# Optimization experiments

Measured on AMD Instinct MI355X. Metric: run time of the kernel, lower is better.

## Reference

```python
"""Hybrid bidirectional encoder trunk (DEPTH layers) applied to two request batches with shared weights.

Per layer (pre-RMSNorm, plain residual adds):
  x <- x + 1/2 * SwiGLU_1(RMSNorm(x))                      (macaron half-step FFN)
  h  = RMSNorm(x)
  [q | k | v | x_rnn | y_rnn | g_attn | g_rnn] = h @ w_in   (single combined input projection)
  attn = banded windowed GQA (|i-j| <= 128) + per-head sink logit + shared T5 relative bias
  rnn  = (RG-LRU_fwd(conv(x_rnn)) + RG-LRU_bwd(conv(x_rnn))) * gelu(y_rnn)
  x <- x + (sigmoid(g_attn) * attn @ w_br_attn + sigmoid(g_rnn) * rnn @ w_br_rnn) @ w_out
  x <- x + 1/2 * SwiGLU_2(RMSNorm(x))
Final RMSNorm.

Inputs:  x_prompt (BATCH, SEQ, D_MODEL), x_sample (DEC_BATCH, DEC_SEQ, D_MODEL), weights stacked over DEPTH.
Outputs: (y_prompt (BATCH, SEQ, D_MODEL), y_sample (DEC_BATCH, DEC_SEQ, D_MODEL)).
"""
import math
import jax, jax.numpy as jnp
from jax import lax
import numpy as np

D_MODEL = 1024
BATCH = 2
SEQ = 8192
DEPTH = 4
DEC_BATCH = 8
DEC_SEQ = 8192

N_HEADS = 8
HEAD_DIM = 128
N_KV_HEADS = 2
GROUP = N_HEADS // N_KV_HEADS
WINDOW = 128
BLK = 128
Q_W = N_HEADS * HEAD_DIM
KV_W = N_KV_HEADS * HEAD_DIM
NUM_BUCKETS = 32
MAX_DISTANCE = 128
D_RNN = 1024
RNN_BLOCKS = 8
RNN_BW = D_RNN // RNN_BLOCKS
CONV_W = 4
CONV_LEFT = 2
LRU_C = 8.0
D_FF = 2816
IN_W = Q_W + 2 * KV_W + 2 * D_RNN + 2 * D_MODEL
SPLIT_POINTS = [Q_W, Q_W + KV_W, Q_W + 2 * KV_W, Q_W + 2 * KV_W + D_RNN,
                Q_W + 2 * KV_W + 2 * D_RNN, Q_W + 2 * KV_W + 2 * D_RNN + D_MODEL]
EPS = 1e-6
NEG_INF = -1e30


def rms_norm(x, g):
    xf = x.astype(jnp.float32)
    y = xf * lax.rsqrt(jnp.mean(xf * xf, axis=-1, keepdims=True) + EPS)
    return (y * g.astype(jnp.float32)).astype(x.dtype)


def swiglu_ffn(x, w_up, w_down):
    gate, up = jnp.split(x @ w_up, 2, axis=-1)
    return (jax.nn.silu(gate) * up) @ w_down


def t5_buckets(rel):
    n = NUM_BUCKETS // 2
    max_exact = n // 2
    ret = (rel > 0).astype(np.int32) * n
    na = np.abs(rel)
    large = max_exact + (np.log(np.maximum(na, 1) / max_exact)
                         / math.log(MAX_DISTANCE / max_exact) * (n - max_exact)).astype(np.int32)
    large = np.minimum(large, n - 1)
    return ret + np.where(na < max_exact, na, large)


def windowed_attention(q, k, v, sink, rel_table):
    B, S = q.shape[0], q.shape[1]
    nb = S // BLK
    qb = q.reshape(B, nb, BLK, N_KV_HEADS, GROUP, HEAD_DIM)

    def band(t):
        tp = jnp.pad(t, ((0, 0), (BLK, BLK), (0, 0), (0, 0))).reshape(B, nb + 2, BLK, N_KV_HEADS, HEAD_DIM)
        return jnp.concatenate([tp[:, :-2], tp[:, 1:-1], tp[:, 2:]], axis=2)

    kb, vb = band(k), band(v)
    scores = jnp.einsum('bnqkgd,bnskd->bnkgqs', qb, kb).astype(jnp.float32) * (HEAD_DIM ** -0.5)

    rel = np.arange(3 * BLK)[None, :] - BLK - np.arange(BLK)[:, None]
    bias = rel_table.astype(jnp.float32)[t5_buckets(rel)]
    bias = jnp.transpose(bias, (2, 0, 1)).reshape(N_KV_HEADS, GROUP, BLK, 3 * BLK)
    jpos = np.arange(nb)[:, None] * BLK - BLK + np.arange(3 * BLK)[None, :]
    mask = (np.abs(rel) <= WINDOW)[None] & ((jpos >= 0) & (jpos < S))[:, None, :]
    mask = mask[None, :, None, None]

    scores = jnp.where(mask, scores + bias, NEG_INF)
    s_h = sink.astype(jnp.float32).reshape(N_KV_HEADS, GROUP, 1, 1)
    m = jnp.maximum(jnp.max(scores, axis=-1, keepdims=True), s_h)
    p = jnp.exp(scores - m)
    probs = p / (jnp.sum(p, axis=-1, keepdims=True) + jnp.exp(s_h - m))
    out = jnp.einsum('bnkgqs,bnskd->bnqkgd', probs.astype(v.dtype), vb)
    return out.reshape(B, S, Q_W)


def depthwise_conv(x, w, b):
    S = x.shape[1]
    xp = jnp.pad(x, ((0, 0), (CONV_LEFT, CONV_W - 1 - CONV_LEFT), (0, 0)))
    y = b
    for tap in range(CONV_W):
        y = y + xp[:, tap:tap + S] * w[tap]
    return y


def linear_scan(a, b):
    def combine(left, right):
        a1, b1 = left
        a2, b2 = right
        return a1 * a2, a2 * b1 + b2
    _, h = lax.associative_scan(combine, (a, b), axis=1)
    return h


def rg_lru_direction(x, lam, w_a, b_a, w_x, b_x, reverse):
    B, S, _ = x.shape
    xb = x.reshape(B, S, RNN_BLOCKS, RNN_BW)
    r = jax.nn.sigmoid(jnp.einsum('bsnc,ncd->bsnd', xb, w_a.astype(jnp.float32)).reshape(B, S, D_RNN)
                       + b_a.astype(jnp.float32))
    i = jax.nn.sigmoid(jnp.einsum('bsnc,ncd->bsnd', xb, w_x.astype(jnp.float32)).reshape(B, S, D_RNN)
                       + b_x.astype(jnp.float32))
    log_a = -LRU_C * r * jax.nn.softplus(-lam.astype(jnp.float32))
    a = jnp.exp(log_a)
    b = jnp.sqrt(-jnp.expm1(2.0 * log_a)) * (i * x)
    if reverse:
        return linear_scan(a[:, ::-1], b[:, ::-1])[:, ::-1]
    return linear_scan(a, b)


def mixer(h, w_in, conv_w, conv_b, lam, w_a, b_a, w_x, b_x, sink, rel_table, w_br_attn, w_br_rnn, w_out):
    B, S, _ = h.shape
    q, k, v, xr, yr, g_attn, g_rnn = jnp.split(h @ w_in, SPLIT_POINTS, axis=-1)
    attn = windowed_attention(q.reshape(B, S, N_HEADS, HEAD_DIM),
                              k.reshape(B, S, N_KV_HEADS, HEAD_DIM),
                              v.reshape(B, S, N_KV_HEADS, HEAD_DIM), sink, rel_table)
    xc = depthwise_conv(xr, conv_w, conv_b).astype(jnp.float32)
    rec = (rg_lru_direction(xc, lam[0], w_a[0], b_a[0], w_x[0], b_x[0], False)
           + rg_lru_direction(xc, lam[1], w_a[1], b_a[1], w_x[1], b_x[1], True))
    rnn = rec.astype(h.dtype) * jax.nn.gelu(yr)
    merged = jax.nn.sigmoid(g_attn) * (attn @ w_br_attn) + jax.nn.sigmoid(g_rnn) * (rnn @ w_br_rnn)
    return merged @ w_out


def trunk(x, ffn1_norm, ffn1_w_up, ffn1_w_down, mix_norm, w_in, conv_w, conv_b, rg_lambda,
          rg_w_a, rg_b_a, rg_w_x, rg_b_x, attn_sink, rel_bias_table, w_br_attn, w_br_rnn, w_out,
          ffn2_norm, ffn2_w_up, ffn2_w_down, final_norm):
    for l in range(DEPTH):
        x = x + 0.5 * swiglu_ffn(rms_norm(x, ffn1_norm[l]), ffn1_w_up[l], ffn1_w_down[l])
        x = x + mixer(rms_norm(x, mix_norm[l]), w_in[l], conv_w[l], conv_b[l], rg_lambda[l],
                      rg_w_a[l], rg_b_a[l], rg_w_x[l], rg_b_x[l], attn_sink[l], rel_bias_table,
                      w_br_attn[l], w_br_rnn[l], w_out[l])
        x = x + 0.5 * swiglu_ffn(rms_norm(x, ffn2_norm[l]), ffn2_w_up[l], ffn2_w_down[l])
    return rms_norm(x, final_norm)


def setup_inputs(seed: int = 0) -> dict:
    key = jax.random.key(seed)
    ks = jax.random.split(key, 26)
    f32 = jnp.float32

    def nrm(k, shape, scale):
        return jax.random.normal(k, shape, f32) * scale

    def gain(k, shape):
        return 1.0 + 0.05 * jax.random.normal(k, shape, f32)

    a0 = jax.random.uniform(ks[7], (DEPTH, 2, D_RNN), f32, 0.9, 0.999)
    return {
        "x_prompt": nrm(ks[0], (BATCH, SEQ, D_MODEL), 1.0),
        "x_sample": nrm(ks[1], (DEC_BATCH, DEC_SEQ, D_MODEL), 1.0),
        "ffn1_norm": gain(ks[2], (DEPTH, D_MODEL)),
        "ffn1_w_up": nrm(ks[3], (DEPTH, D_MODEL, 2 * D_FF), D_MODEL ** -0.5),
        "ffn1_w_down": nrm(ks[4], (DEPTH, D_FF, D_MODEL), D_FF ** -0.5),
        "mix_norm": gain(ks[5], (DEPTH, D_MODEL)),
        "w_in": nrm(ks[6], (DEPTH, D_MODEL, IN_W), D_MODEL ** -0.5),
        "conv_w": nrm(ks[8], (DEPTH, CONV_W, D_RNN), CONV_W ** -0.5),
        "conv_b": nrm(ks[9], (DEPTH, D_RNN), 0.02),
        "rg_lambda": jnp.log(a0) - jnp.log1p(-a0),
        "rg_w_a": nrm(ks[10], (DEPTH, 2, RNN_BLOCKS, RNN_BW, RNN_BW), RNN_BW ** -0.5),
        "rg_b_a": nrm(ks[11], (DEPTH, 2, D_RNN), 0.02),
        "rg_w_x": nrm(ks[12], (DEPTH, 2, RNN_BLOCKS, RNN_BW, RNN_BW), RNN_BW ** -0.5),
        "rg_b_x": nrm(ks[13], (DEPTH, 2, D_RNN), 0.02),
        "attn_sink": nrm(ks[14], (DEPTH, N_HEADS), 0.5),
        "rel_bias_table": nrm(ks[15], (NUM_BUCKETS, N_HEADS), 0.5),
        "w_br_attn": nrm(ks[16], (DEPTH, Q_W, D_MODEL), Q_W ** -0.5),
        "w_br_rnn": nrm(ks[17], (DEPTH, D_RNN, D_MODEL), D_RNN ** -0.5),
        "w_out": nrm(ks[18], (DEPTH, D_MODEL, D_MODEL), D_MODEL ** -0.5),
        "ffn2_norm": gain(ks[19], (DEPTH, D_MODEL)),
        "ffn2_w_up": nrm(ks[20], (DEPTH, D_MODEL, 2 * D_FF), D_MODEL ** -0.5),
        "ffn2_w_down": nrm(ks[21], (DEPTH, D_FF, D_MODEL), D_FF ** -0.5),
        "final_norm": gain(ks[22], (D_MODEL,)),
    }


def reference(x_prompt, x_sample, ffn1_norm, ffn1_w_up, ffn1_w_down, mix_norm, w_in, conv_w, conv_b,
              rg_lambda, rg_w_a, rg_b_a, rg_w_x, rg_b_x, attn_sink, rel_bias_table, w_br_attn,
              w_br_rnn, w_out, ffn2_norm, ffn2_w_up, ffn2_w_down, final_norm):
    y_prompt = trunk(x_prompt, ffn1_norm, ffn1_w_up, ffn1_w_down, mix_norm, w_in, conv_w, conv_b,
                     rg_lambda, rg_w_a, rg_b_a, rg_w_x, rg_b_x, attn_sink, rel_bias_table, w_br_attn,
                     w_br_rnn, w_out, ffn2_norm, ffn2_w_up, ffn2_w_down, final_norm)
    y_sample = trunk(x_sample, ffn1_norm, ffn1_w_up, ffn1_w_down, mix_norm, w_in, conv_w, conv_b,
                     rg_lambda, rg_w_a, rg_b_a, rg_w_x, rg_b_x, attn_sink, rel_bias_table, w_br_attn,
                     w_br_rnn, w_out, ffn2_norm, ffn2_w_up, ffn2_w_down, final_norm)
    return (y_prompt, y_sample)
```

## Files before the change

### kernel.hip

```cpp
#include <hip/hip_runtime.h>
#include <hip/hip_cooperative_groups.h>
#include <cstdio>
#include <cstdint>
namespace cg = cooperative_groups;

#ifndef PER_PHASE_LAUNCH
#define PER_PHASE_LAUNCH 0
#endif

#ifndef PROBE_SKIP
#define PROBE_SKIP 0
#endif
#ifndef EN
#define EN 0xffff
#endif
#define LAS __attribute__((address_space(3)))
typedef unsigned short bf16_t;
typedef short bf16x8 __attribute__((ext_vector_type(8)));
typedef float f32x4 __attribute__((ext_vector_type(4)));
typedef unsigned u32x4 __attribute__((ext_vector_type(4)));
typedef unsigned u32x2 __attribute__((ext_vector_type(2)));

constexpr int D = 1024, DFF = 2816, INW = 5632, SEQ = 8192, DEPTH = 4;
constexpr int T_P = 16384, T_ALL = 81920, T_MAX = 81920, NSEQ = 10, PW = 3584;
constexpr int C_XR = 0, C_Q = 1024, C_K = 2048, C_V = 2304, C_YR = 2560;
constexpr int N_RNN_ITEMS = 160;
constexpr float LOG2E = 1.4426950408889634f;

constexpr size_t OFF_CTL = 0;
constexpr size_t OFF_BIAS = 4096;
constexpr size_t OFF_SSQ = 16384;
constexpr size_t OFF_W = OFF_SSQ + (size_t)T_MAX * 16 * 4;
constexpr size_t W_UP1 = 0;
constexpr size_t W_DN1 = W_UP1 + (size_t)INW * D * 2;
constexpr size_t W_IN = W_DN1 + (size_t)D * DFF * 2;
constexpr size_t W_BRA = W_IN + (size_t)INW * D * 2;
constexpr size_t W_BRR = W_BRA + (size_t)D * D * 2;
constexpr size_t W_OUT = W_BRR + (size_t)D * D * 2;
constexpr size_t W_UP2 = W_OUT + (size_t)D * D * 2;
constexpr size_t W_DN2 = W_UP2 + (size_t)INW * D * 2;
constexpr size_t W_RG = W_DN2 + (size_t)D * DFF * 2;
constexpr size_t W_END = W_RG + (size_t)2 * 8 * 256 * 128 * 2;
constexpr size_t OFF_XB = OFF_W + W_END;
constexpr size_t OFF_PROJ = OFF_XB + (size_t)T_MAX * D * 2;
constexpr size_t OFF_HB = OFF_PROJ + (size_t)T_MAX * PW * 2;
constexpr size_t OFF_BAR = OFF_HB + (size_t)T_MAX * D * 2;
constexpr size_t WS_NEED = OFF_BAR + 16384;
constexpr int LDS_BYTES = 132 * 1024;

enum { K_WCVT = 0, K_UP1, K_DN1, K_PROJA, K_PROJ, K_MIX1, K_MIX2, K_BRA, K_BRR, K_OUT, K_UP2, K_DN2, K_PER_LAYER };
constexpr int NPC = 1 + DEPTH * K_PER_LAYER + 1;
constexpr int NPH = NPC;

__constant__ unsigned char c_bucket[257] = {
15,15,15,15,15,15,15,15,15,15,15,15,15,15,15,15,15,15,15,15,15,15,15,15,15,15,15,15,15,15,15,15,15,15,15,15,15,15,14,14,14,14,14,14,14,14,14,14,14,14,14,14,14,14,14,14,14,14,14,14,14,14,14,14,14,13,13,13,13,13,13,13,13,13,13,13,13,13,13,13,13,13,13,12,12,12,12,12,12,12,12,12,12,12,12,12,12,11,11,11,11,11,11,11,11,11,10,10,10,10,10,10,10,9,9,9,9,8,8,8,8,7,6,5,4,3,2,1,0,17,18,19,20,21,22,23,24,24,24,24,25,25,25,25,26,26,26,26,26,26,26,27,27,27,27,27,27,27,27,27,28,28,28,28,28,28,28,28,28,28,28,28,28,28,29,29,29,29,29,29,29,29,29,29,29,29,29,29,29,29,29,29,30,30,30,30,30,30,30,30,30,30,30,30,30,30,30,30,30,30,30,30,30,30,30,30,30,30,30,31,31,31,31,31,31,31,31,31,31,31,31,31,31,31,31,31,31,31,31,31,31,31,31,31,31,31,31,31,31,31,31,31,31,31,31,31,31};

struct Params { const float* in[23]; float* out; unsigned char* ws; };
typedef const volatile __attribute__((address_space(4))) unsigned long long* kargp_t;
__device__ __forceinline__ unsigned long long KARG(int i) { kargp_t kp = (kargp_t)__builtin_amdgcn_kernarg_segment_ptr(); const unsigned long long v = kp[i];
    const unsigned lo = __builtin_amdgcn_readfirstlane((unsigned)v), hi = __builtin_amdgcn_readfirstlane((unsigned)(v >> 32)); return ((unsigned long long)hi << 32) | lo; }
__device__ __forceinline__ const float* PIN(int i) { return (const float*)KARG(i); }
__device__ __forceinline__ float* POUT() { return (float*)KARG(23); }
__device__ __forceinline__ unsigned char* PWS() { return (unsigned char*)KARG(24); }
__device__ __forceinline__ int TID() { int t = threadIdx.x; asm volatile("" : "+v"(t)); return t; }
__device__ __forceinline__ int BID() { int b = *(const volatile LAS int*)(unsigned)(LDS_BYTES - 24); return __builtin_amdgcn_readfirstlane(b); }
__device__ __forceinline__ unsigned cvt_pk_bf16(float lo, float hi) { unsigned r; asm volatile("v_cvt_pk_bf16_f32 %0, %1, %2" : "=v"(r) : "v"(lo), "v"(hi)); return r; }
__device__ __forceinline__ float bf_lo(unsigned w) { return __uint_as_float(w << 16); }
__device__ __forceinline__ float bf_hi(unsigned w) { return __uint_as_float(w & 0xffff0000u); }
__device__ __forceinline__ float bf_1(bf16_t h) { return __uint_as_float(((unsigned)h) << 16); }
__device__ __forceinline__ float fast_sigmoid(float x) { return __builtin_amdgcn_rcpf(1.0f + __expf(-x)); }
__device__ __forceinline__ float row_rs(const float* ssq, int row) {
    const f32x4* p = (const f32x4*)(ssq + (size_t)row * 16);
    const f32x4 a = p[0], b = p[1], c = p[2], d = p[3];
    const float s = (((a[0] + a[1]) + (a[2] + a[3])) + ((b[0] + b[1]) + (b[2] + b[3]))) + (((c[0] + c[1]) + (c[2] + c[3])) + ((d[0] + d[1]) + (d[2] + d[3])));
    return __builtin_amdgcn_rsqf(s * (1.0f / 1024.0f) + 1e-6f);
}


__device__ __forceinline__ float row_rs4(const float* ssq, int row, int fq) {
    const f32x4 a = *(const f32x4*)(ssq + (size_t)row * 16 + fq * 4);
    float s = (a[0] + a[1]) + (a[2] + a[3]);
    s += __shfl_xor(s, 16); s += __shfl_xor(s, 32);
    return __builtin_amdgcn_rsqf(s * (1.0f / 1024.0f) + 1e-6f);
}

#define XB_TMO      128
#define XB_XCNT(j)  (256  + 64 * (j))
#define XB_XSUB(j)  (1280 + 64 * (j))
#define XB_XGEN(j)  (2304 + 64 * (j))
#define XB_TOP      3328
#define XB_TOPGEN   3392
#define XCD_BAR_WORDS 3456
#define XB_SPIN_CAP (1u << 22)
__device__ __forceinline__ unsigned xb_ld(unsigned* p)              { return __hip_atomic_load(p, __ATOMIC_RELAXED, __HIP_MEMORY_SCOPE_AGENT); }
__device__ __forceinline__ unsigned xb_add(unsigned* p, unsigned v) { return __hip_atomic_fetch_add(p, v, __ATOMIC_RELAXED, __HIP_MEMORY_SCOPE_AGENT); }
__device__ __forceinline__ unsigned xb_xcc_id() { return (unsigned)__builtin_amdgcn_s_getreg((3 << 11) | 20) & 0xFu; }
#define XB_SPIN(cond, bar) do { unsigned _sp = 0; while (cond) { __builtin_amdgcn_s_sleep(1); \
    if ((++_sp & 255u) == 0u) { if (xb_ld(&(bar)[XB_TMO])) break; if (_sp > XB_SPIN_CAP) { atomicAdd(&(bar)[XB_TMO], 1u); break; } } } } while (0)
__device__ __forceinline__ void xcd_barrier_complete(unsigned* bar, unsigned x, unsigned& nloc, unsigned& nx) {
    const unsigned G = gridDim.x;
    unsigned sum, cnt, mine, sp = 0u;
    for (;;) {
        sum = 0u; cnt = 0u; mine = 0u;
#pragma unroll
        for (unsigned j = 0; j < 16; ++j) { const unsigned c = xb_ld(&bar[XB_XCNT(j)]); sum += c; cnt += (c > 0u) ? 1u : 0u; mine = (j == x) ? c : mine; }
        if (sum == G) break;
        __builtin_amdgcn_s_sleep(1);
        if ((++sp & 255u) == 0u) { if (xb_ld(&bar[XB_TMO])) break; if (sp > XB_SPIN_CAP) { atomicAdd(&bar[XB_TMO], 1u); break; } }
    }
    nloc = mine > 0u ? mine : 1u; nx = cnt > 0u ? cnt : 1u;
}
__device__ __forceinline__ void xcd_barrier(unsigned* bar, volatile LAS unsigned* st) {
    asm volatile("s_waitcnt vmcnt(0)" ::: "memory");
    __syncthreads();
    if (TID() == 0) {
        const unsigned x = xb_xcc_id();
        __builtin_amdgcn_s_waitcnt(0);
        unsigned nloc = st[0], nx = st[1];
// ... 7 lines not shown
            const unsigned tg = og / nx;
            if (og + 1u == (tg + 1u) * nx) xb_add(&bar[XB_TOPGEN], 1u);
            else XB_SPIN(xb_ld(&bar[XB_TOPGEN]) == tg, bar);
            __builtin_amdgcn_fence(__ATOMIC_ACQUIRE, "agent");
            xb_add(&bar[XB_XGEN(x)], 1u);
            asm volatile("s_waitcnt vmcnt(0)" ::: "memory");
        } else {
            XB_SPIN(xb_ld(&bar[XB_XGEN(x)]) == gen, bar);
            __builtin_amdgcn_fence(__ATOMIC_ACQUIRE, "agent");
            asm volatile("s_waitcnt vmcnt(0)" ::: "memory");
        }
    }
    __syncthreads();
}

__device__ __forceinline__ void sub_arrive_wait(unsigned* cnt, unsigned need, bool arrive) {
    asm volatile("s_waitcnt vmcnt(0)" ::: "memory");
    __syncthreads();
    if (TID() == 0) {
        if (arrive) { __builtin_amdgcn_fence(__ATOMIC_RELEASE, "agent"); asm volatile("s_waitcnt vmcnt(0)" ::: "memory"); (void)xb_add(cnt, 1u); }
        unsigned sp = 0u;
        while (xb_ld(cnt) < need) { __builtin_amdgcn_s_sleep(2); if (++sp > (1u << 24)) break; }
        __builtin_amdgcn_fence(__ATOMIC_ACQUIRE, "agent");
        asm volatile("s_waitcnt vmcnt(0)" ::: "memory");
    }
    __syncthreads();
}

namespace pg8 {
constexpr int BM = 256, BK = 64, HALF = 128, HTB = HALF * BK * 2, STAGE_BYTES = 8 * HTB, NXCD = 8, WGM = 8;
__device__ __forceinline__ int lds_byte(int r, int c) { const int st = (r >> 4) * 2 + (c >> 5), rr = r & 15, cc = c & 31, ob = rr * 64 + cc * 2; return st * 1024 + (ob ^ (((ob >> 9) & 1) << 5)); }
__device__ __forceinline__ void stage_rc(int b, int& R, int& C) { const int st = b / 1024, sb = b % 1024, swz = sb ^ (((sb >> 9) & 1) << 5); R = (st >> 1) * 16 + swz / 64; C = (st & 1) * 32 + (swz % 64) / 2; }
__device__ __forceinline__ int perm32(int rho) { const int n = rho >> 4, i = rho & 15; return 8 * (i >> 2) + 4 * n + (i & 3); }
struct Unit { int pm, pn; };
struct Gemm { const bf16_t* A; const bf16_t* Bt; int lda, ldb, M, N, K; };
struct StaticOrder {
    int nM, nN, nwg, G, c;
    __device__ void init(int M, int N, int G_, int c_) { nM = M / BM; nN = N / BM; nwg = nM * nN; G = G_; c = c_; }
    __device__ bool next(int i, Unit& u) const {
        const long L = (long)i * G + c; if (L >= nwg) return false;
        int wgid = (int)L; { const int q = nwg / NXCD, r = nwg % NXCD, xcd = wgid % NXCD, off = wgid / NXCD; wgid = (xcd < r ? xcd * (q + 1) : r * (q + 1) + (xcd - r) * q) + off; }
        const int nig = WGM * nN, gid = wgid / nig, fm = gid * WGM, gsz = (nM - fm) < WGM ? (nM - fm) : WGM;
        u.pm = fm + ((wgid % nig) % gsz); u.pn = (wgid % nig) / gsz; return true;
    }
};

template <class Epi, bool ALIGN_EPI = true, bool SP2 = true>
__device__ __forceinline__ void gemm_phase(LAS unsigned char* lds, const Gemm g, const Epi& E, int Gw = -1, int cw = 0) {
    const int tid = TID(), wid = __builtin_amdgcn_readfirstlane(tid >> 6), lane = tid & 63, wr = wid >> 2, wc = wid & 3, fr = lane & 15, fq = lane >> 4;
    const int K = g.K, nt = K / BK;
    StaticOrder S; if (Gw < 0) S.init(g.M, g.N, gridDim.x, BID()); else S.init(g.M, g.N, Gw, cw);
    unsigned voffA[2], voffB[2];
#pragma unroll
    for (int i = 0; i < 2; ++i) { int R, C; stage_rc(tid * 16 + i * 8192, R, C); const int Rb = Epi::PERM ? ((R & ~31) + perm32(R & 31)) : R;
        voffA[i] = (unsigned)(R * g.lda + C) * 2u; voffB[i] = (unsigned)(Rb * g.ldb + C) * 2u; }
    const size_t kstep = (size_t)(BK * 2);
    const size_t hstepA = (size_t)HALF * g.lda * 2, hstepB = (size_t)HALF * g.ldb * 2;
    const size_t tstepA = 2 * hstepA, tstepB = 2 * hstepB;
    const unsigned ldsw = (unsigned)wid * 1024u;
    const int aoff = lds_byte(wr * 64 + fr, fq * 8), boff = lds_byte(wc * 32 + fr, fq * 8);
#define PG8_SA(b, h) (((b) * 2 + (h)) * HTB)
#define PG8_SB(b, h) ((4 + (b) * 2 + (h)) * HTB)
#define PG8_STAGE(bufoff, gbase, voff) do { _Pragma("unroll") for (int _i = 0; _i < 2; ++_i) \
        __builtin_amdgcn_global_load_lds((const unsigned*)((const char*)(gbase) + (voff)[_i]), (LAS unsigned*)(lds + (bufoff) + ldsw + _i * 8192), 16, 0, 0); } while (0)
#define PG8_LDA(dst, b, h) do { _Pragma("unroll") for (int m = 0; m < 4; ++m) _Pragma("unroll") for (int k = 0; k < 2; ++k) dst[m][k] = *(const LAS bf16x8*)(lds + PG8_SA(b, h) + aoff + m * 2048 + k * 1024); } while (0)
#define PG8_LDB(dst, b, h) do { _Pragma("unroll") for (int n = 0; n < 2; ++n) _Pragma("unroll") for (int k = 0; k < 2; ++k) dst[n][k] = *(const LAS bf16x8*)(lds + PG8_SB(b, h) + boff + n * 2048 + k * 1024); } while (0)
#define PG8_MMA(ai, bj, At, Bt) do { __builtin_amdgcn_s_setprio(1); _Pragma("unroll") for (int m = 0; m < 4; ++m) _Pragma("unroll") for (int n = 0; n < 2; ++n) _Pragma("unroll") for (int k = 0; k < 2; ++k) \
        acc[ai][bj][m][n] = __builtin_amdgcn_mfma_f32_16x16x32_bf16(Bt[n][k], At[m][k], acc[ai][bj][m][n], 0, 0, 0); __builtin_amdgcn_s_setprio(0); } while (0)
#define PG8_WAIT_V(n) asm volatile("s_waitcnt vmcnt(" #n ")" ::: "memory")
#define PG8_WAIT_L(n) asm volatile("s_waitcnt lgkmcnt(" #n ")" ::: "memory")
#define PG8_BAR __builtin_amdgcn_s_barrier()
#define PG8_SCHED __builtin_amdgcn_sched_barrier(0)
    Unit cur, nxt; int ui = 0;
    if (!S.next(0, cur)) return;
    f32x4 acc[2][2][4][2];
#pragma unroll
    for (int a = 0; a < 2; ++a)
#pragma unroll
        for (int b = 0; b < 2; ++b)
#pragma unroll
            for (int m = 0; m < 4; ++m)
#pragma unroll
                for (int n = 0; n < 2; ++n) acc[a][b][m][n] = (f32x4){0.f, 0.f, 0.f, 0.f};
    bf16x8 At[4][2], B0[2][2], B1[2][2];
    const char* cA = (const char*)g.A + (size_t)cur.pm * tstepA; const char* cB = (const char*)g.Bt + (size_t)cur.pn * tstepB;
    if constexpr (SP2) {
        PG8_STAGE(PG8_SB(0, 0), cB, voffB); PG8_STAGE(PG8_SB(0, 1), cB + hstepB, voffB); PG8_STAGE(PG8_SA(0, 0), cA, voffA); PG8_STAGE(PG8_SA(0, 1), cA + hstepA, voffA);
        if (wr == 1) PG8_BAR;
        PG8_WAIT_V(2); PG8_BAR;
        PG8_STAGE(PG8_SB(1, 0), cB + kstep, voffB); PG8_STAGE(PG8_SA(1, 0), cA + kstep, voffA); PG8_STAGE(PG8_SB(1, 1), cB + hstepB + kstep, voffB);
        PG8_WAIT_V(6); PG8_BAR;
    } else {
    PG8_STAGE(PG8_SB(0, 0), cB, voffB); PG8_STAGE(PG8_SA(0, 0), cA, voffA); PG8_STAGE(PG8_SB(0, 1), cB + hstepB, voffB); PG8_STAGE(PG8_SA(0, 1), cA + hstepA, voffA);
    if (wr == 1) PG8_BAR;
    PG8_WAIT_V(4); PG8_BAR;
    PG8_STAGE(PG8_SB(1, 0), cB + kstep, voffB); PG8_STAGE(PG8_SA(1, 0), cA + kstep, voffA); PG8_STAGE(PG8_SB(1, 1), cB + hstepB + kstep, voffB);
    PG8_WAIT_V(6); PG8_BAR;
    }
    for (;;) {
        const bool has_next = S.next(ui + 1, nxt);
        const char* nA = has_next ? (const char*)g.A + (size_t)nxt.pm * tstepA : cA; const char* nB = has_next ? (const char*)g.Bt + (size_t)nxt.pn * tstepB : cB;
        for (int t = 0; t < nt; t += 2) {
            const bool last = (t == nt - 2);
            const char* a1 = cA + (size_t)(t + 1) * kstep;
            const char* a2 = last ? nA : cA + (size_t)(t + 2) * kstep; const char* b2 = last ? nB : cB + (size_t)(t + 2) * kstep;
            const char* a3 = a2 + kstep; const char* b3 = b2 + kstep;
            if constexpr (SP2) {
            PG8_LDB(B0, 0, 0); PG8_LDB(B1, 0, 1); PG8_SCHED; PG8_LDA(At, 0, 0); PG8_STAGE(PG8_SA(1, 1), a1 + hstepA, voffA);
            PG8_WAIT_V(8); PG8_WAIT_L(0); PG8_BAR; PG8_MMA(0, 0, At, B0); PG8_MMA(0, 1, At, B1); PG8_BAR; PG8_SCHED;
            PG8_LDA(At, 0, 1); PG8_STAGE(PG8_SB(0, 0), b2, voffB); PG8_STAGE(PG8_SB(0, 1), b2 + hstepB, voffB); PG8_STAGE(PG8_SA(0, 0), a2, voffA);
            PG8_WAIT_V(8); PG8_WAIT_L(0); PG8_BAR; PG8_MMA(1, 0, At, B0); PG8_MMA(1, 1, At, B1); PG8_BAR; PG8_SCHED;
            PG8_LDB(B0, 1, 0); PG8_LDB(B1, 1, 1); PG8_SCHED; PG8_LDA(At, 1, 0); PG8_STAGE(PG8_SA(0, 1), a2 + hstepA, voffA);
            PG8_WAIT_V(8); PG8_WAIT_L(0); PG8_BAR; PG8_MMA(0, 0, At, B0); PG8_MMA(0, 1, At, B1); PG8_BAR; PG8_SCHED;
            PG8_LDA(At, 1, 1); PG8_STAGE(PG8_SB(1, 0), b3, voffB); PG8_STAGE(PG8_SB(1, 1), b3 + hstepB, voffB); PG8_STAGE(PG8_SA(1, 0), a3, voffA);
            PG8_WAIT_V(8); PG8_WAIT_L(0); PG8_BAR; PG8_MMA(1, 0, At, B0); PG8_MMA(1, 1, At, B1); PG8_BAR; PG8_SCHED;
            } else {
            PG8_LDB(B0, 0, 0); PG8_SCHED; PG8_LDA(At, 0, 0); PG8_STAGE(PG8_SA(1, 1), a1 + hstepA, voffA);
            PG8_WAIT_L(8); PG8_BAR; PG8_WAIT_L(0); PG8_MMA(0, 0, At, B0); PG8_BAR; PG8_SCHED;
            PG8_LDB(B1, 0, 1); PG8_STAGE(PG8_SB(0, 0), b2, voffB);
            PG8_BAR; PG8_WAIT_L(0); PG8_MMA(0, 1, At, B1); PG8_BAR;
            PG8_LDA(At, 0, 1); PG8_STAGE(PG8_SA(0, 0), a2, voffA);
            PG8_BAR; PG8_WAIT_L(0); PG8_MMA(1, 0, At, B0); PG8_BAR; PG8_SCHED;
            PG8_STAGE(PG8_SB(0, 1), b2 + hstepB, voffB);
            PG8_WAIT_V(6); PG8_BAR; PG8_MMA(1, 1, At, B1); PG8_BAR;
            PG8_LDB(B0, 1, 0); PG8_SCHED; PG8_LDA(At, 1, 0); PG8_STAGE(PG8_SA(0, 1), a2 + hstepA, voffA);
            PG8_WAIT_L(8); PG8_BAR; PG8_WAIT_L(0); PG8_MMA(0, 0, At, B0); PG8_BAR; PG8_SCHED;
            PG8_LDB(B1, 1, 1); PG8_STAGE(PG8_SB(1, 0), b3, voffB);
            PG8_BAR; PG8_WAIT_L(0); PG8_MMA(0, 1, At, B1); PG8_BAR;
            PG8_LDA(At, 1, 1); PG8_STAGE(PG8_SA(1, 0), a3, voffA);
            PG8_BAR; PG8_WAIT_L(0); PG8_MMA(1, 0, At, B0); PG8_BAR; PG8_SCHED;
            PG8_STAGE(PG8_SB(1, 1), b3 + hstepB, voffB);
            PG8_WAIT_V(6); PG8_BAR; PG8_MMA(1, 1, At, B1); PG8_BAR;
            }
        }
        if constexpr (ALIGN_EPI) { if (wr == 0) PG8_BAR; }
        E(acc, cur, wr, wc, fr, fq);
        if (!has_next) break;
#pragma unroll
        for (int a = 0; a < 2; ++a)
#pragma unroll
            for (int b = 0; b < 2; ++b)
#pragma unroll
                for (int m = 0; m < 4; ++m)
#pragma unroll
                    for (int n = 0; n < 2; ++n) acc[a][b][m][n] = (f32x4){0.f, 0.f, 0.f, 0.f};
        cur = nxt; cA = nA; cB = nB; ++ui;
        if constexpr (ALIGN_EPI) { if (wr == 1) PG8_BAR; }
    }
    PG8_WAIT_V(0);
    if constexpr (!ALIGN_EPI) { if (wr == 0) PG8_BAR; }
    PG8_BAR;
#undef PG8_SA
#undef PG8_SB
#undef PG8_STAGE
#undef PG8_LDA
#undef PG8_LDB
#undef PG8_MMA
#undef PG8_WAIT_V
#undef PG8_WAIT_L
#undef PG8_BAR
#undef PG8_SCHED
}

struct EpiSwiGLU {
    static constexpr bool PERM = true;
    const float* ssq; bf16_t* mid;
    __device__ __forceinline__ void operator()(const f32x4 (&acc)[2][2][4][2], const Unit& u, int wr, int wc, int fr, int fq) const {
        const int row0 = u.pm * BM + wr * 64 + fr, col0 = u.pn * 128 + wc * 32 + 8 * fq;
#pragma unroll
        for (int ai = 0; ai < 2; ++ai)
#pragma unroll
            for (int m = 0; m < 4; ++m) {
                const int row = row0 + ai * HALF + m * 16; const float rs = row_rs4(ssq, row, fq), rs2 = rs * rs, nrs = -LOG2E * rs;
                float o[8];
#pragma unroll
                for (int n = 0; n < 2; ++n)
#pragma unroll
                    for (int j = 0; j < 4; ++j) {
                        const float g = acc[ai][0][m][n][j], uu = acc[ai][1][m][n][j];
                        o[n * 4 + j] = (g * uu) * rs2 * __builtin_amdgcn_rcpf(1.0f + __builtin_amdgcn_exp2f(g * nrs)); }
                u32x4 w; w.x = cvt_pk_bf16(o[0], o[1]); w.y = cvt_pk_bf16(o[2], o[3]); w.z = cvt_pk_bf16(o[4], o[5]); w.w = cvt_pk_bf16(o[6], o[7]);
                *(u32x4*)(mid + (size_t)row * DFF + col0) = w;
            }
    }
};
struct EpiResid {
    static constexpr bool PERM = true;
    const float* xin; const float* xin_hi; float* xout; bf16_t* xb; float* ssq; float scale;
    __device__ __forceinline__ void operator()(const f32x4 (&acc)[2][2][4][2], const Unit& u, int wr, int wc, int fr, int fq) const {
        const int row0 = u.pm * BM + wr * 64 + fr, col0 = u.pn * BM + wc * 32 + 8 * fq;
        const float* xin = (u.pm * BM < T_P) ? this->xin : xin_hi;
#pragma unroll
        for (int ai = 0; ai < 2; ++ai)
#pragma unroll
            for (int m = 0; m < 4; ++m) {
                const int row = row0 + ai * HALF + m * 16; const size_t off = (size_t)row * D + col0; float ss = 0.f;
#pragma unroll
                for (int bj = 0; bj < 2; ++bj) {
                    const f32x4 xo0 = *(const f32x4*)(xin + off + bj * HALF), xo1 = *(const f32x4*)(xin + off + bj * HALF + 4);
                    const f32x4 xn0 = xo0 + acc[ai][bj][m][0] * scale, xn1 = xo1 + acc[ai][bj][m][1] * scale;
                    *(f32x4*)(xout + off + bj * HALF) = xn0; *(f32x4*)(xout + off + bj * HALF + 4) = xn1;
                    ss += ((xn0[0] * xn0[0] + xn0[1] * xn0[1]) + (xn0[2] * xn0[2] + xn0[3] * xn0[3])) + ((xn1[0] * xn1[0] + xn1[1] * xn1[1]) + (xn1[2] * xn1[2] + xn1[3] * xn1[3]));
                    u32x4 w; w.x = cvt_pk_bf16(xn0[0], xn0[1]); w.y = cvt_pk_bf16(xn0[2], xn0[3]); w.z = cvt_pk_bf16(xn1[0], xn1[1]); w.w = cvt_pk_bf16(xn1[2], xn1[3]);
                    *(u32x4*)(xb + off + bj * HALF) = w;
                }
                ss += __shfl_xor(ss, 16); ss += __shfl_xor(ss, 32);
                if (fq == 0) ssq[(size_t)row * 16 + u.pn * 4 + wc] = ss;
                if (m == 3) asm volatile("" ::: "memory");
            }
    }
};
struct EpiProj {
    static constexpr bool PERM = true;
    const float* ssq; bf16_t* proj; int pitch;
    __device__ __forceinline__ void operator()(const f32x4 (&acc)[2][2][4][2], const Unit& u, int wr, int wc, int fr, int fq) const {
        const int row0 = u.pm * BM + wr * 64 + fr, col0 = u.pn * BM + wc * 32 + 8 * fq;
#pragma unroll
        for (int ai = 0; ai < 2; ++ai)
#pragma unroll
            for (int m = 0; m < 4; ++m) {
                const int row = row0 + ai * HALF + m * 16; const float rs = row_rs4(ssq, row, fq);
#pragma unroll
                for (int bj = 0; bj < 2; ++bj) {
                    const f32x4 v0 = acc[ai][bj][m][0] * rs, v1 = acc[ai][bj][m][1] * rs;
                    u32x4 w; w.x = cvt_pk_bf16(v0[0], v0[1]); w.y = cvt_pk_bf16(v0[2], v0[3]); w.z = cvt_pk_bf16(v1[0], v1[1]); w.w = cvt_pk_bf16(v1[2], v1[3]);
                    *(u32x4*)(proj + (size_t)row * pitch + col0 + bj * HALF) = w;
                }
            }
    }
};
struct EpiYG {
    static constexpr bool PERM = true;
    const float* ssq; bf16_t* proj; const bf16_t* hb;
    __device__ __forceinline__ void operator()(const f32x4 (&acc)[2][2][4][2], const Unit& u, int wr, int wc, int fr, int fq) const {
        const int row0 = u.pm * BM + wr * 64 + fr, col0 = (u.pn & 3) * BM + wc * 32 + 8 * fq;
        const bool isy = u.pn < 4;
#pragma unroll
        for (int ai = 0; ai < 2; ++ai)
#pragma unroll
            for (int m = 0; m < 4; ++m) {
                const int row = row0 + ai * HALF + m * 16; const float rs = row_rs4(ssq, row, fq);
#pragma unroll
                for (int bj = 0; bj < 2; ++bj) {
                    float o[8];
#pragma unroll
                    for (int n = 0; n < 2; ++n)
#pragma unroll
                        for (int j = 0; j < 4; ++j) o[n * 4 + j] = acc[ai][bj][m][n][j] * rs;
                    bf16_t* dst = proj + (size_t)row * PW + (isy ? C_YR : C_XR) + col0 + bj * HALF;
                    if (isy) {
                        const u32x4 fw = *(const u32x4*)dst; const u32x4 bw = *(const u32x4*)(hb + (size_t)row * D + col0 + bj * HALF);
                        const float hs[8] = {bf_lo(fw.x) + bf_lo(bw.x), bf_hi(fw.x) + bf_hi(bw.x), bf_lo(fw.y) + bf_lo(bw.y), bf_hi(fw.y) + bf_hi(bw.y),
                                             bf_lo(fw.z) + bf_lo(bw.z), bf_hi(fw.z) + bf_hi(bw.z), bf_lo(fw.w) + bf_lo(bw.w), bf_hi(fw.w) + bf_hi(bw.w)};
#pragma unroll
                        for (int i = 0; i < 8; ++i) { const float y = o[i]; o[i] = hs[i] * y * fast_sigmoid(1.5957691216057308f * (y + 0.044715f * y * y * y)); }
                    }
                    u32x4 w; w.x = cvt_pk_bf16(o[0], o[1]); w.y = cvt_pk_bf16(o[2], o[3]); w.z = cvt_pk_bf16(o[4], o[5]); w.w = cvt_pk_bf16(o[6], o[7]);
                    *(u32x4*)dst = w;
                }
            }
    }
};
template <int SECOND> struct EpiBranch {
    static constexpr bool PERM = true;
    bf16_t* proj; bf16_t* hb;
    __device__ __forceinline__ void operator()(const f32x4 (&acc)[2][2][4][2], const Unit& u, int wr, int wc, int fr, int fq) const {
        const int row0 = u.pm * BM + wr * 64 + fr, col0 = u.pn * BM + wc * 32 + 8 * fq;
#pragma unroll
        for (int ai = 0; ai < 2; ++ai)
#pragma unroll
            for (int m = 0; m < 4; ++m) {
                const int row = row0 + ai * HALF + m * 16;
#pragma unroll
                for (int bj = 0; bj < 2; ++bj) {
                    bf16_t* pm1 = proj + (size_t)row * PW + C_XR + col0 + bj * HALF;
                    bf16_t* pg = SECOND ? hb + (size_t)row * D + col0 + bj * HALF : pm1;
                    const u32x4 gw = *(const u32x4*)pg;
                    float gv[8] = {bf_lo(gw.x), bf_hi(gw.x), bf_lo(gw.y), bf_hi(gw.y), bf_lo(gw.z), bf_hi(gw.z), bf_lo(gw.w), bf_hi(gw.w)};
                    float o[8];
#pragma unroll
                    for (int n = 0; n < 2; ++n)
#pragma unroll
                        for (int j = 0; j < 4; ++j) o[n * 4 + j] = fast_sigmoid(gv[n * 4 + j]) * acc[ai][bj][m][n][j];
                    if (SECOND) {
                        const u32x4 mw = *(const u32x4*)pm1;
                        o[0] += bf_lo(mw.x); o[1] += bf_hi(mw.x); o[2] += bf_lo(mw.y); o[3] += bf_hi(mw.y); o[4] += bf_lo(mw.z); o[5] += bf_hi(mw.z); o[6] += bf_lo(mw.w); o[7] += bf_hi(mw.w);
                    }
                    u32x4 w; w.x = cvt_pk_bf16(o[0], o[1]); w.y = cvt_pk_bf16(o[2], o[3]); w.z = cvt_pk_bf16(o[4], o[5]); w.w = cvt_pk_bf16(o[6], o[7]);
                    *(u32x4*)pg = w;
                }
            }
    }
};
}

template <int MAP>
__device__ __forceinline__ void cvt_item(const float* W, int K, int N, bf16_t* Wt, int ldk, const float* gain, LAS float* scr, int item, int lane) {
    const int nblk = N / 32, kb = item / nblk, nb = item % nblk, k0 = 64 * kb, n0 = 32 * nb;
#pragma unroll 8
    for (int i = 0; i < 32; ++i) { const int kk = 2 * i + (lane >> 5); scr[kk * 33 + (lane & 31)] = W[(size_t)(k0 + kk) * N + n0 + (lane & 31)]; }
    asm volatile("s_waitcnt lgkmcnt(0)" ::: "memory");
    const int c = lane & 7;
    float gk[8];
#pragma unroll
    for (int j = 0; j < 8; ++j) gk[j] = gain ? gain[k0 + 8 * c + j] : 1.0f;
#pragma unroll
    for (int j = 0; j < 4; ++j) { const int n = (lane >> 3) + 8 * j; const LAS float* s = scr + (8 * c) * 33 + n;
        u32x4 o; o.x = cvt_pk_bf16(s[0 * 33] * gk[0], s[1 * 33] * gk[1]); o.y = cvt_pk_bf16(s[2 * 33] * gk[2], s[3 * 33] * gk[3]);
        o.z = cvt_pk_bf16(s[4 * 33] * gk[4], s[5 * 33] * gk[5]); o.w = cvt_pk_bf16(s[6 * 33] * gk[6], s[7 * 33] * gk[7]);
        const int ng = n0 + n; int drow = ng;
        if (MAP == 1) { const int half = ng / DFF, r = ng % DFF; drow = (r / 128) * 256 + half * 128 + (r % 128); }
        if (MAP == 2) { drow = ng < 1536 ? ng + 1024 : (ng < 2560 ? ng - 1536 : ng); }
        *(u32x4*)(Wt + (size_t)drow * ldk + k0 + 8 * c) = o; }
    asm volatile("s_waitcnt lgkmcnt(0)" ::: "memory");
}

__device__ __forceinline__ void phase_wcvt(LAS unsigned char* lds, int layer) {
    const int tid = TID(), wave = tid >> 6, lane = tid & 63;
    LAS float* scr = (LAS float*)(lds + wave * 8704);
    unsigned char* wb = PWS() + OFF_W;
    const int gw = BID() * 8 + wave, NGW = gridDim.x * 8;
    constexpr int I_UP = (D / 64) * (INW / 32), I_DN = (DFF / 64) * (D / 32), I_SQ = (D / 64) * (D / 32), I_RG = 32 * 8;
    constexpr int NIT = 3 * I_UP + 2 * I_DN + 3 * I_SQ + I_RG;
    for (int it = gw; it < NIT; it += NGW) {
        int r = it;
        if (r < I_UP) { cvt_item<1>(PIN(3) + (size_t)layer * D * INW, D, INW, (bf16_t*)(wb + W_UP1), D, PIN(2) + layer * D, scr, r, lane); continue; } r -= I_UP;
        if (r < I_UP) { cvt_item<1>(PIN(20) + (size_t)layer * D * INW, D, INW, (bf16_t*)(wb + W_UP2), D, PIN(19) + layer * D, scr, r, lane); continue; } r -= I_UP;
        if (r < I_UP) { cvt_item<2>(PIN(6) + (size_t)layer * D * INW, D, INW, (bf16_t*)(wb + W_IN), D, PIN(5) + layer * D, scr, r, lane); continue; } r -= I_UP;
        if (r < I_DN) { cvt_item<0>(PIN(4) + (size_t)layer * DFF * D, DFF, D, (bf16_t*)(wb + W_DN1), DFF, nullptr, scr, r, lane); continue; } r -= I_DN;
// ... 237 lines not shown
            for (int q8 = 0; q8 < 8; ++q8) { const int q = hq * 8 + q8; const int rho = DIR == 0 ? q : 15 - q; const int mt = rho >> 2, kgp = rho & 3;
                if (kg == kgp) start[mt] = carry;
                carry = Ar[q8] * carry + Br[q8]; }
        }
        hcarry = carry;
        if (it > 0) {
#pragma unroll
            for (int i = 0; i < 2; ++i) { const int c = tid + 512 * i; const u32x4 v = *(const LAS u32x4*)(OUTB + (buf ^ 1) * 16384 + c * 16);
                *(u32x4*)(hout + (seqbase + (size_t)(sub - stp) * 64 + (c >> 4)) * hpitch + n * 128 + (c & 15) * 8) = v; }
        }
        {   LAS unsigned short* ob = (LAS unsigned short*)(OUTB + buf * 16384 + (kg * 4) * 256 + (w * 16 + l16) * 2);
#pragma unroll
            for (int mt = 0; mt < 4; ++mt)
#pragma unroll
                for (int rp = 0; rp < 2; ++rp) {
                    const float h0 = aX[mt][2 * rp] + aA[mt][2 * rp] * start[mt], h1 = aX[mt][2 * rp + 1] + aA[mt][2 * rp + 1] * start[mt];
                    const unsigned pk = cvt_pk_bf16(h0, h1);
                    ob[(mt * 16 + 2 * rp) * 128] = (unsigned short)(pk & 0xffffu); ob[(mt * 16 + 2 * rp + 1) * 128] = (unsigned short)(pk >> 16);
                }
        }
        RNN_BAR();
    }
    {
#pragma unroll
        for (int i = 0; i < 2; ++i) { const int c = tid + 512 * i; const u32x4 v = *(const LAS u32x4*)(OUTB + (127 & 1) * 16384 + c * 16);
            *(u32x4*)(hout + (seqbase + (size_t)(first + 127 * stp) * 64 + (c >> 4)) * hpitch + n * 128 + (c & 15) * 8) = v; }
    }
#undef RNN_LOADR
#undef RNN_PUT
#undef RNN_CONV
#undef RNN_BAR
}

__device__ __forceinline__ void phase_attn(LAS unsigned char* lds, bf16_t* proj, int layer, int nseq, unsigned* ctr) {
    LAS int* slot = (LAS int*)(lds + LDS_BYTES - 16);
    const int total = nseq * 256;
    const float* biasG = (const float*)(PWS() + OFF_BIAS);
    for (;;) {
        __syncthreads();
        if (TID() == 0) *slot = (int)atomicAdd(ctr, 1u);
        __syncthreads();
        const int idx = *slot;
        if (idx >= total) break;
        attn_unit(lds, proj, biasG, PIN(14) + layer * 8, idx >> 8, (idx >> 2) & 63, (idx >> 1) & 1, idx & 1);
    }
}
__device__ __forceinline__ void rnn_by_id(LAS unsigned char* lds, bf16_t* proj, int layer, int wk) {
    bf16_t* hb = (bf16_t*)(PWS() + OFF_HB);
    if (wk & 1) rnn_item<1>(lds, proj, hb, D, layer, wk >> 4, (wk >> 1) & 7); else rnn_item<0>(lds, proj, proj + C_YR, PW, layer, wk >> 4, (wk >> 1) & 7);
}
__global__ void __launch_bounds__(512) mega(Params p, int ph_lo, int ph_hi) {
    extern __shared__ __attribute__((aligned(16))) unsigned char lds_raw[];
    LAS unsigned char* lds = (LAS unsigned char*)lds_raw;
    if (TID() == 0) { volatile LAS unsigned* xst = (volatile LAS unsigned*)(lds + LDS_BYTES - 32); xst[0] = 0u; xst[1] = 0u; const unsigned rank_ = xb_add(&((unsigned*)(PWS() + OFF_BAR))[XB_XCNT(xb_xcc_id())], 1u);
        *(volatile LAS int*)(lds + LDS_BYTES - 24) = (int)blockIdx.x; *(volatile LAS int*)(lds + LDS_BYTES - 20) = (int)rank_; }
    __syncthreads();
#ifdef PROBE_PASS_MASK
    constexpr int NPASS = 2;
#else
    constexpr int NPASS = 1;
#endif
    for (int pass = 0; pass < NPASS; ++pass)
    for (int ph = ph_lo; ph < ph_hi; ++ph) {
#ifdef PROBE_PASS_MASK
        if (pass == 0) { const int q_ = ph; const int bit_ = q_ == 0 ? 0 : (q_ == NPC - 1 ? 1 : 2 + (q_ - 1) % K_PER_LAYER); if (!((PROBE_PASS_MASK >> bit_) & 1)) continue; }
#endif
        unsigned char* const wsb = PWS();
        bf16_t* xb = (bf16_t*)(wsb + OFF_XB); bf16_t* proj = (bf16_t*)(wsb + OFF_PROJ); float* ssq = (float*)(wsb + OFF_SSQ);
        unsigned char* wb = wsb + OFF_W; unsigned* ctl = (unsigned*)(wsb + OFF_CTL) + (NPASS - 1 - pass) * 512;
        const int q = ph;
        constexpr int T = T_ALL;
        float* xo = POUT();
        bf16_t* hb = (bf16_t*)(wsb + OFF_HB);
        if (q == 0) { if (EN & 1) phase_pro(PIN(0), PIN(1) - (size_t)T_P * D, T); }
        else if (q == NPC - 1) { if (EN & 1) phase_fin(xo, T); }
        else {
            const int layer = (q - 1) / K_PER_LAYER, kind = (q - 1) % K_PER_LAYER;
            if (kind == K_WCVT) { if (EN & 2) phase_wcvt(lds, layer); }
            else if (kind == K_UP1 || kind == K_UP2) {
                pg8::Gemm g{xb, (const bf16_t*)(wb + (kind == K_UP1 ? W_UP1 : W_UP2)), D, D, T, INW, D};
                pg8::EpiSwiGLU E{ssq, proj};
                pg8::gemm_phase(lds, g, E);
            } else if (kind == K_DN1 || kind == K_DN2 || kind == K_OUT) {
                pg8::Gemm g; pg8::EpiResid E;
                if (kind == K_OUT) { g = pg8::Gemm{hb, (const bf16_t*)(wb + W_OUT), D, D, T, D, D}; E = pg8::EpiResid{xo, xo, xo, xb, ssq, 1.0f}; }
                else { g = pg8::Gemm{proj, (const bf16_t*)(wb + (kind == K_DN1 ? W_DN1 : W_DN2)), DFF, DFF, T, D, DFF};
                       const bool l0 = (kind == K_DN1 && layer == 0); E = pg8::EpiResid{l0 ? PIN(0) : xo, l0 ? PIN(1) - (size_t)T_P * D : xo, xo, xb, ssq, 0.5f}; }
                pg8::gemm_phase(lds, g, E);
            } else if (kind == K_PROJA) {
                pg8::Gemm g{xb, (const bf16_t*)(wb + W_IN), D, D, T, 1024, D};
                pg8::EpiProj E{ssq, proj + C_XR, PW};
                pg8::gemm_phase(lds, g, E);
            } else if (kind == K_PROJ) {
                pg8::Gemm g{xb, (const bf16_t*)(wb + W_IN) + (size_t)1024 * D, D, D, T, 1536, D};
                pg8::EpiProj E{ssq, proj + 1024, PW};
                const int nb = (int)gridDim.x;
                if (nb >= N_RNN_ITEMS + 64) {
                    unsigned* sub = ctl + 256 + layer * 16;
                    if (BID() < N_RNN_ITEMS) { rnn_by_id(lds, proj, layer, BID()); sub_arrive_wait(sub, (unsigned)(nb - N_RNN_ITEMS), false); }
                    else { pg8::gemm_phase(lds, g, E, nb - N_RNN_ITEMS, BID() - N_RNN_ITEMS); sub_arrive_wait(sub, (unsigned)(nb - N_RNN_ITEMS), true); }
                    phase_attn(lds, proj, layer, NSEQ, ctl + layer * 16);
                } else {
                    pg8::gemm_phase(lds, g, E);
                    for (int wk = BID(); wk < N_RNN_ITEMS; wk += nb) { __syncthreads(); rnn_by_id(lds, proj, layer, wk); }
                }
            } else if (kind == K_MIX1) {
                phase_attn(lds, proj, layer, NSEQ, ctl + layer * 16);
            } else if (kind == K_MIX2) {
                pg8::Gemm g{xb, (const bf16_t*)(wb + W_IN) + (size_t)2560 * D, D, D, T, 2048, D};
                pg8::EpiYG E{ssq, proj, hb};
                pg8::gemm_phase(lds, g, E);
            } else if (kind == K_BRA) {
                { pg8::Gemm g{proj + C_Q, (const bf16_t*)(wb + W_BRA), PW, D, T, D, D};
                  pg8::EpiBranch<0> E{proj, hb};
                  pg8::gemm_phase(lds, g, E); }
                { pg8::Gemm g{xb, (const bf16_t*)(wb + W_IN) + (size_t)4608 * D, D, D, T, 1024, D};
                  pg8::EpiProj E{ssq, hb, D};
                  pg8::gemm_phase(lds, g, E); }
            } else {
                pg8::Gemm g{proj + C_YR, (const bf16_t*)(wb + W_BRR), PW, D, T, D, D};
                pg8::EpiBranch<1> E{proj, hb};
                pg8::gemm_phase(lds, g, E);
            }
        }
        if (ph + 1 < ph_hi || pass + 1 < NPASS) {
#ifdef USE_CG_SYNC
            if (true) cg::this_grid().sync();
#else
            if (ph == ph_lo && pass == 0) {
                cg::this_grid().sync();
                if (TID() == 0) {
                    unsigned* bar = (unsigned*)(PWS() + OFF_BAR); const unsigned per = gridDim.x / 8u; bool ok = (gridDim.x % 8u) == 0u;
#pragma unroll
                    for (unsigned j = 0; j < 16; ++j) { const unsigned c = xb_ld(&bar[XB_XCNT(j)]); ok = ok && (c == (j < 8u ? per : 0u)); }
                    const unsigned x = xb_xcc_id(); const unsigned rank = (unsigned)*(volatile LAS int*)(lds + LDS_BYTES - 20);
                    if (ok && x < 8u && rank < per) *(volatile LAS int*)(lds + LDS_BYTES - 24) = (int)(rank * 8u + x);
                }
                __syncthreads();
            }
#endif
            else xcd_barrier((unsigned*)(PWS() + OFF_BAR), (volatile LAS unsigned*)(lds + LDS_BYTES - 32));
        }
#ifdef PROBE_SYNC3
        if (ph + 1 < ph_hi) { cg::this_grid().sync(); cg::this_grid().sync(); }
#endif
    }
}

extern "C" void kernel_launch(void* const* d_in, const int* in_sizes, int n_in, void* d_out, int out_size, void* d_ws, size_t ws_size, hipStream_t stream) {
    static int grid = 0;
    if (grid == 0) {
        if (n_in != 23 || ws_size < WS_NEED) { fprintf(stderr, "kernel_launch: need 23 inputs and %zu bytes of workspace (got %d, %zu)\n", (size_t)WS_NEED, n_in, ws_size); grid = -1; return; }
        int dev = 0, cus = 0, per_cu = 0;
        hipGetDevice(&dev);
        hipDeviceGetAttribute(&cus, hipDeviceAttributeMultiprocessorCount, dev);
        if (hipFuncSetAttribute((const void*)mega, hipFuncAttributeMaxDynamicSharedMemorySize, LDS_BYTES) != hipSuccess) { fprintf(stderr, "hipFuncSetAttribute failed\n"); grid = -1; return; }
        hipOccupancyMaxActiveBlocksPerMultiprocessor(&per_cu, (const void*)mega, 512, LDS_BYTES);
        if (per_cu < 1) { fprintf(stderr, "occupancy query says %d blocks/CU\n", per_cu); per_cu = 1; }
        (void)hipGetLastError();
        grid = cus * 1;
    }
    if (grid < 0) return;
    hipMemsetAsync((char*)d_ws + OFF_CTL, 0, 4096, stream);
    hipMemsetAsync((char*)d_ws + OFF_BAR, 0, 16384, stream);
    Params p{};
    for (int i = 0; i < 23; ++i) p.in[i] = (const float*)d_in[i];
    p.out = (float*)d_out; p.ws = (unsigned char*)d_ws;
#if PER_PHASE_LAUNCH
    for (int ph = 0; ph < NPH; ++ph) hipLaunchKernelGGL(mega, dim3(grid), dim3(512), LDS_BYTES, stream, p, ph, ph + 1);
#else
    int lo = 0, hi = NPH;
    void* args[] = {&p, &lo, &hi};
    hipError_t e = hipLaunchCooperativeKernel((const void*)mega, dim3(grid), dim3(512), args, LDS_BYTES, stream);
    if (e != hipSuccess) fprintf(stderr, "cooperative launch failed: %s (grid %d)\n", hipGetErrorString(e), grid);
#endif
}
```

Before: 21.63 ms.

## Widen per-wave N footprint for projection GEMMs and drop XCD-aware block remap

```diff
diff --git a/kernel.hip b/kernel.hip
--- a/kernel.hip
+++ b/kernel.hip
@@ -63,7 +63,7 @@
 __device__ __forceinline__ float* POUT() { return (float*)KARG(23); }
 __device__ __forceinline__ unsigned char* PWS() { return (unsigned char*)KARG(24); }
 __device__ __forceinline__ int TID() { int t = threadIdx.x; asm volatile("" : "+v"(t)); return t; }
-__device__ __forceinline__ int BID() { int b = *(const volatile LAS int*)(unsigned)(LDS_BYTES - 24); return __builtin_amdgcn_readfirstlane(b); }
+__device__ __forceinline__ int BID() { int b = blockIdx.x; asm volatile("" : "+s"(b)); return b; }
 __device__ __forceinline__ unsigned cvt_pk_bf16(float lo, float hi) { unsigned r; asm volatile("v_cvt_pk_bf16_f32 %0, %1, %2" : "=v"(r) : "v"(lo), "v"(hi)); return r; }
 __device__ __forceinline__ float bf_lo(unsigned w) { return __uint_as_float(w << 16); }
 __device__ __forceinline__ float bf_hi(unsigned w) { return __uint_as_float(w & 0xffff0000u); }
@@ -177,11 +177,12 @@
     StaticOrder S; if (Gw < 0) S.init(g.M, g.N, gridDim.x, BID()); else S.init(g.M, g.N, Gw, cw);
     unsigned voffA[2], voffB[2];
 #pragma unroll
-    for (int i = 0; i < 2; ++i) { int R, C; stage_rc(tid * 16 + i * 8192, R, C); const int Rb = Epi::PERM ? ((R & ~31) + perm32(R & 31)) : R;
+    for (int i = 0; i < 2; ++i) { int R, C; stage_rc(tid * 16 + i * 8192, R, C);
+        const int Rb = Epi::WIDE ? (64 * (R >> 5) + perm32(R & 31)) : (Epi::PERM ? ((R & ~31) + perm32(R & 31)) : R);
         voffA[i] = (unsigned)(R * g.lda + C) * 2u; voffB[i] = (unsigned)(Rb * g.ldb + C) * 2u; }
     const size_t kstep = (size_t)(BK * 2);
-    const size_t hstepA = (size_t)HALF * g.lda * 2, hstepB = (size_t)HALF * g.ldb * 2;
-    const size_t tstepA = 2 * hstepA, tstepB = 2 * hstepB;
+    const size_t hstepA = (size_t)HALF * g.lda * 2, hstepB = (size_t)(Epi::WIDE ? 32 : HALF) * g.ldb * 2;
+    const size_t tstepA = 2 * hstepA, tstepB = (size_t)BM * g.ldb * 2;
     const unsigned ldsw = (unsigned)wid * 1024u;
     const int aoff = lds_byte(wr * 64 + fr, fq * 8), boff = lds_byte(wc * 32 + fr, fq * 8);
 #define PG8_SA(b, h) (((b) * 2 + (h)) * HTB)
@@ -288,7 +289,7 @@
 }
 
 struct EpiSwiGLU {
-    static constexpr bool PERM = true;
+    static constexpr bool PERM = true, WIDE = false;
     const float* ssq; bf16_t* mid;
     __device__ __forceinline__ void operator()(const f32x4 (&acc)[2][2][4][2], const Unit& u, int wr, int wc, int fr, int fq) const {
         const int row0 = u.pm * BM + wr * 64 + fr, col0 = u.pn * 128 + wc * 32 + 8 * fq;
@@ -310,7 +311,7 @@
     }
 };
 struct EpiResid {
-    static constexpr bool PERM = true;
+    static constexpr bool PERM = true, WIDE = false;
     const float* xin; const float* xin_hi; float* xout; bf16_t* xb; float* ssq; float scale;
     __device__ __forceinline__ void operator()(const f32x4 (&acc)[2][2][4][2], const Unit& u, int wr, int wc, int fr, int fq) const {
         const int row0 = u.pm * BM + wr * 64 + fr, col0 = u.pn * BM + wc * 32 + 8 * fq;
@@ -336,10 +337,10 @@
     }
 };
 struct EpiProj {
-    static constexpr bool PERM = true;
+    static constexpr bool PERM = true, WIDE = true;
     const float* ssq; bf16_t* proj; int pitch;
     __device__ __forceinline__ void operator()(const f32x4 (&acc)[2][2][4][2], const Unit& u, int wr, int wc, int fr, int fq) const {
-        const int row0 = u.pm * BM + wr * 64 + fr, col0 = u.pn * BM + wc * 32 + 8 * fq;
+        const int row0 = u.pm * BM + wr * 64 + fr, col0 = u.pn * BM + wc * 64 + 8 * fq;
 #pragma unroll
         for (int ai = 0; ai < 2; ++ai)
 #pragma unroll
@@ -349,16 +350,16 @@
                 for (int bj = 0; bj < 2; ++bj) {
                     const f32x4 v0 = acc[ai][bj][m][0] * rs, v1 = acc[ai][bj][m][1] * rs;
                     u32x4 w; w.x = cvt_pk_bf16(v0[0], v0[1]); w.y = cvt_pk_bf16(v0[2], v0[3]); w.z = cvt_pk_bf16(v1[0], v1[1]); w.w = cvt_pk_bf16(v1[2], v1[3]);
-                    *(u32x4*)(proj + (size_t)row * pitch + col0 + bj * HALF) = w;
+                    *(u32x4*)(proj + (size_t)row * pitch + col0 + bj * 32) = w;
                 }
             }
     }
 };
 struct EpiYG {
-    static constexpr bool PERM = true;
+    static constexpr bool PERM = true, WIDE = true;
     const float* ssq; bf16_t* proj; const bf16_t* hb;
     __device__ __forceinline__ void operator()(const f32x4 (&acc)[2][2][4][2], const Unit& u, int wr, int wc, int fr, int fq) const {
-        const int row0 = u.pm * BM + wr * 64 + fr, col0 = (u.pn & 3) * BM + wc * 32 + 8 * fq;
+        const int row0 = u.pm * BM + wr * 64 + fr, col0 = (u.pn & 3) * BM + wc * 64 + 8 * fq;
         const bool isy = u.pn < 4;
 #pragma unroll
         for (int ai = 0; ai < 2; ++ai)
@@ -372,9 +373,9 @@
                     for (int n = 0; n < 2; ++n)
 #pragma unroll
                         for (int j = 0; j < 4; ++j) o[n * 4 + j] = acc[ai][bj][m][n][j] * rs;
-                    bf16_t* dst = proj + (size_t)row * PW + (isy ? C_YR : C_XR) + col0 + bj * HALF;
+                    bf16_t* dst = proj + (size_t)row * PW + (isy ? C_YR : C_XR) + col0 + bj * 32;
                     if (isy) {
-                        const u32x4 fw = *(const u32x4*)dst; const u32x4 bw = *(const u32x4*)(hb + (size_t)row * D + col0 + bj * HALF);
+                        const u32x4 fw = *(const u32x4*)dst; const u32x4 bw = *(const u32x4*)(hb + (size_t)row * D + col0 + bj * 32);
                         const float hs[8] = {bf_lo(fw.x) + bf_lo(bw.x), bf_hi(fw.x) + bf_hi(bw.x), bf_lo(fw.y) + bf_lo(bw.y), bf_hi(fw.y) + bf_hi(bw.y),
                                              bf_lo(fw.z) + bf_lo(bw.z), bf_hi(fw.z) + bf_hi(bw.z), bf_lo(fw.w) + bf_lo(bw.w), bf_hi(fw.w) + bf_hi(bw.w)};
 #pragma unroll
@@ -387,10 +388,10 @@
     }
 };
 template <int SECOND> struct EpiBranch {
-    static constexpr bool PERM = true;
+    static constexpr bool PERM = true, WIDE = true;
     bf16_t* proj; bf16_t* hb;
     __device__ __forceinline__ void operator()(const f32x4 (&acc)[2][2][4][2], const Unit& u, int wr, int wc, int fr, int fq) const {
-        const int row0 = u.pm * BM + wr * 64 + fr, col0 = u.pn * BM + wc * 32 + 8 * fq;
+        const int row0 = u.pm * BM + wr * 64 + fr, col0 = u.pn * BM + wc * 64 + 8 * fq;
 #pragma unroll
         for (int ai = 0; ai < 2; ++ai)
 #pragma unroll
@@ -398,8 +399,8 @@
                 const int row = row0 + ai * HALF + m * 16;
 #pragma unroll
                 for (int bj = 0; bj < 2; ++bj) {
-                    bf16_t* pm1 = proj + (size_t)row * PW + C_XR + col0 + bj * HALF;
-                    bf16_t* pg = SECOND ? hb + (size_t)row * D + col0 + bj * HALF : pm1;
+                    bf16_t* pm1 = proj + (size_t)row * PW + C_XR + col0 + bj * 32;
+                    bf16_t* pg = SECOND ? hb + (size_t)row * D + col0 + bj * 32 : pm1;
                     const u32x4 gw = *(const u32x4*)pg;
                     float gv[8] = {bf_lo(gw.x), bf_hi(gw.x), bf_lo(gw.y), bf_hi(gw.y), bf_lo(gw.z), bf_hi(gw.z), bf_lo(gw.w), bf_hi(gw.w)};
                     float o[8];
@@ -743,8 +744,7 @@
 __global__ void __launch_bounds__(512) mega(Params p, int ph_lo, int ph_hi) {
     extern __shared__ __attribute__((aligned(16))) unsigned char lds_raw[];
     LAS unsigned char* lds = (LAS unsigned char*)lds_raw;
-    if (TID() == 0) { volatile LAS unsigned* xst = (volatile LAS unsigned*)(lds + LDS_BYTES - 32); xst[0] = 0u; xst[1] = 0u; const unsigned rank_ = xb_add(&((unsigned*)(PWS() + OFF_BAR))[XB_XCNT(xb_xcc_id())], 1u);
-        *(volatile LAS int*)(lds + LDS_BYTES - 24) = (int)blockIdx.x; *(volatile LAS int*)(lds + LDS_BYTES - 20) = (int)rank_; }
+    if (TID() == 0) { volatile LAS unsigned* xst = (volatile LAS unsigned*)(lds + LDS_BYTES - 32); xst[0] = 0u; xst[1] = 0u; (void)xb_add(&((unsigned*)(PWS() + OFF_BAR))[XB_XCNT(xb_xcc_id())], 1u); }
     __syncthreads();
 #ifdef PROBE_PASS_MASK
     constexpr int NPASS = 2;
@@ -818,17 +818,7 @@
 #ifdef USE_CG_SYNC
             if (true) cg::this_grid().sync();
 #else
-            if (ph == ph_lo && pass == 0) {
-                cg::this_grid().sync();
-                if (TID() == 0) {
-                    unsigned* bar = (unsigned*)(PWS() + OFF_BAR); const unsigned per = gridDim.x / 8u; bool ok = (gridDim.x % 8u) == 0u;
-#pragma unroll
-                    for (unsigned j = 0; j < 16; ++j) { const unsigned c = xb_ld(&bar[XB_XCNT(j)]); ok = ok && (c == (j < 8u ? per : 0u)); }
-                    const unsigned x = xb_xcc_id(); const unsigned rank = (unsigned)*(volatile LAS int*)(lds + LDS_BYTES - 20);
-                    if (ok && x < 8u && rank < per) *(volatile LAS int*)(lds + LDS_BYTES - 24) = (int)(rank * 8u + x);
-                }
-                __syncthreads();
-            }
+            if (ph == ph_lo && pass == 0) cg::this_grid().sync();
 #endif
             else xcd_barrier((unsigned*)(PWS() + OFF_BAR), (volatile LAS unsigned*)(lds + LDS_BYTES - 32));
         }
```

Result: no change. 21.55 ms (-0.3%).
